# Optimization experiments

Hardware: AMD Instinct MI355X
Metric: run time of the kernel (lower is better)

## Reference

```python
import math
import jax
import jax.numpy as jnp
from jax import lax
import numpy as np

D_MODEL = 1024
BATCH = 8
SEQ = 2048
DEPTH = 2

CTX_LEN = 256
GRID_W = 64
MIX_WIDTH = D_MODEL
LRU_WIDTH = MIX_WIDTH // 2
LRU_BLOCK = 64
LRU_HEADS = LRU_WIDTH // LRU_BLOCK
LRU_C = 8.0
SSD_INNER = MIX_WIDTH - LRU_WIDTH
SSD_HEAD_DIM = 64
SSD_HEADS = SSD_INNER // SSD_HEAD_DIM
SSD_GROUPS = 2
SSD_HPG = SSD_HEADS // SSD_GROUPS
SSD_STATE = 128
SSD_CHUNK = 128
SSD_XBC = SSD_INNER + 2 * SSD_GROUPS * SSD_STATE
SSD_DT = 2 * SSD_HEADS
CONV_K = 4
CONV_LEFT = 1
D_FF = 4 * D_MODEL
N_SCAN_COLS = LRU_WIDTH + SSD_XBC + SSD_DT
N_IN_COLS = N_SCAN_COLS + LRU_WIDTH + SSD_INNER
N_MOD = 6
EPS = 1e-6


def _rmsnorm(x, g):
    xf = x.astype(jnp.float32)
    y = xf * lax.rsqrt(jnp.mean(xf * xf, axis=-1, keepdims=True) + EPS)
    return (y * g.astype(jnp.float32)).astype(x.dtype)


def _modulate(h, shift, scale):
    return h * (1.0 + scale) + shift


def _sq_relu_mlp(h, w1, w2):
    return jnp.square(jax.nn.relu(h @ w1)) @ w2


def _dwconv(u, w, b):
    y = lax.conv_general_dilated(
        u, w[:, None, :].astype(u.dtype), window_strides=(1,),
        padding=[(CONV_LEFT, CONV_K - 1 - CONV_LEFT)],
        dimension_numbers=('NWC', 'WIO', 'NWC'), feature_group_count=u.shape[-1])
    return y + b.astype(u.dtype)


def _to_col_major(t, rows):
    b, l, ch = t.shape
    return t.reshape(b, rows, GRID_W, ch).swapaxes(1, 2).reshape(b, l, ch)


def _from_col_major(t, rows):
    b, l, ch = t.shape
    return t.reshape(b, GRID_W, rows, ch).swapaxes(1, 2).reshape(b, l, ch)


def _flip(t, d):
    return jnp.flip(t, axis=1) if d else t


def _compose(left, right):
    return left[0] * right[0], right[0] * left[1] + right[1]


def _linear_scan(a, b, h0):
    a_cum, h = lax.associative_scan(_compose, (a, b), axis=1)
    if h0 is None:
        return h
    return h + a_cum * h0[:, None]


def _lru_coeffs(u, wa, ba, wx, bx, lam):
    bsz, ln, _ = u.shape
    uf = u.astype(jnp.float32)
    ub = uf.reshape(bsz, ln, LRU_HEADS, LRU_BLOCK)
    r = jax.nn.sigmoid(jnp.einsum('blhi,hij->blhj', ub, wa.astype(jnp.float32)).reshape(bsz, ln, LRU_WIDTH) + ba.astype(jnp.float32))
    i = jax.nn.sigmoid(jnp.einsum('blhi,hij->blhj', ub, wx.astype(jnp.float32)).reshape(bsz, ln, LRU_WIDTH) + bx.astype(jnp.float32))
    log_a = -LRU_C * r * jax.nn.softplus(-lam.astype(jnp.float32))
    return jnp.exp(log_a), jnp.sqrt(-jnp.expm1(2.0 * log_a)) * (i * uf)


def _rglru_bidir(u_ctx, u_lat, wa, ba, wx, bx, lam, need_ctx_out):
    ys_ctx, ys_lat = [], []
    for d in range(2):
        a, b = _lru_coeffs(_flip(u_ctx, d), wa[d], ba[d], wx[d], bx[d], lam[d])
        h_ctx = _linear_scan(a, b, None)
        a, b = _lru_coeffs(_flip(u_lat, d), wa[d], ba[d], wx[d], bx[d], lam[d])
        h_lat = _linear_scan(a, b, h_ctx[:, -1])
        ys_lat.append(_flip(h_lat, d))
        if need_ctx_out:
            ys_ctx.append(_flip(h_ctx, d))
    y_ctx = ys_ctx[0] + ys_ctx[1] if need_ctx_out else None
    return y_ctx, ys_lat[0] + ys_lat[1]


def _ssd_chunked(x, log_a, bm, cm, h0, want_y, want_final):
    bsz, ln = x.shape[0], x.shape[1]
    nc = ln // SSD_CHUNK
    X = x.reshape(bsz, nc, SSD_CHUNK, SSD_GROUPS, SSD_HPG, SSD_HEAD_DIM)
    A = log_a.reshape(bsz, nc, SSD_CHUNK, SSD_GROUPS, SSD_HPG)
    Bc = bm.reshape(bsz, nc, SSD_CHUNK, SSD_GROUPS, SSD_STATE)
    Cc = cm.reshape(bsz, nc, SSD_CHUNK, SSD_GROUPS, SSD_STATE)
    a_cs = jnp.cumsum(A, axis=2)
    a_last = a_cs[:, :, -1]
    states = jnp.einsum('bclgn,bclge,bclgep->bcgepn', Bc, jnp.exp(a_last[:, :, None] - a_cs), X)
    chunk_cum = jnp.cumsum(jnp.pad(a_last, ((0, 0), (1, 0), (0, 0), (0, 0))), axis=1)
    row_idx = np.arange(0 if want_y else nc, nc + 1 if want_final else nc)
    if h0 is None:
        col_idx = np.arange(1, nc + 1)
        states_all = states
    else:
        col_idx = np.arange(0, nc + 1)
        h0g = h0.reshape(bsz, SSD_GROUPS, SSD_HPG, SSD_HEAD_DIM, SSD_STATE)
        states_all = jnp.concatenate([h0g[:, None], states], axis=1)
    seg = chunk_cum[:, row_idx][:, :, None] - chunk_cum[:, col_idx][:, None, :]
    cmask = (row_idx[:, None] >= col_idx[None, :])[None, :, :, None, None]
    decay_chunk = jnp.exp(jnp.where(cmask, seg, -jnp.inf))
    new_states = jnp.einsum('bzkge,bkgepn->bzgepn', decay_chunk, states_all)
    final = new_states[:, -1].reshape(bsz, SSD_HEADS, SSD_HEAD_DIM, SSD_STATE) if want_final else None
    y = None
    if want_y:
        prev = new_states[:, :nc]
        seg_in = a_cs[:, :, :, None] - a_cs[:, :, None, :]
        tri = np.tril(np.ones((SSD_CHUNK, SSD_CHUNK), dtype=bool))[None, None, :, :, None, None]
        l_mat = jnp.exp(jnp.where(tri, seg_in, -jnp.inf))
        cb = jnp.einsum('bclgn,bcsgn->bclsg', Cc, Bc)
        y_diag = jnp.einsum('bclsg,bclsge,bcsgep->bclgep', cb, l_mat, X)
        y_off = jnp.einsum('bclgn,bcgepn,bclge->bclgep', Cc, prev, jnp.exp(a_cs))
        y = (y_diag + y_off).reshape(bsz, ln, SSD_HEADS, SSD_HEAD_DIM)
    return y, final


def _ssd_unpack(xbc, dtr):
    bsz, ln, _ = xbc.shape
    xs, bm, cm = jnp.split(xbc.astype(jnp.float32), [SSD_INNER, SSD_INNER + SSD_GROUPS * SSD_STATE], axis=-1)
    return (xs.reshape(bsz, ln, SSD_HEADS, SSD_HEAD_DIM),
            bm.reshape(bsz, ln, SSD_GROUPS, SSD_STATE),
            cm.reshape(bsz, ln, SSD_GROUPS, SSD_STATE),
            dtr.astype(jnp.float32).reshape(bsz, ln, 2, SSD_HEADS))


def _ssd_bidir(xbc_c, dt_c, xbc_l, dt_l, dt_bias, a_log, d_skip, need_ctx_out):
    xs_c, b_c, cm_c, dtr_c = _ssd_unpack(xbc_c, dt_c)
    xs_l, b_l, cm_l, dtr_l = _ssd_unpack(xbc_l, dt_l)

    def drive(xs, dtr, d):
        dt = jax.nn.softplus(dtr[:, :, d] + dt_bias[d].astype(jnp.float32))
        return xs * dt[..., None], dt * (-jnp.exp(a_log[d].astype(jnp.float32)))

    ys_ctx, ys_lat = [], []
    for d in range(2):
        xc, ac = drive(xs_c, dtr_c, d)
        yc, hc = _ssd_chunked(_flip(xc, d), _flip(ac, d), _flip(b_c, d), _flip(cm_c, d), None, need_ctx_out, True)
        xl, al = drive(xs_l, dtr_l, d)
        yl, _ = _ssd_chunked(_flip(xl, d), _flip(al, d), _flip(b_l, d), _flip(cm_l, d), hc, True, False)
        ys_lat.append(_flip(yl, d))
        if need_ctx_out:
            ys_ctx.append(_flip(yc, d))
    skip = d_skip.astype(jnp.float32)[:, None]
    y_lat = ys_lat[0] + ys_lat[1] + skip * xs_l
    y_ctx = ys_ctx[0] + ys_ctx[1] + skip * xs_c if need_ctx_out else None
    return y_ctx, y_lat


def _gated_group_rmsnorm(y, z, g):
    yf = y * jax.nn.silu(z.astype(jnp.float32))
    b, l, w = yf.shape
    yg = yf.reshape(b, l, SSD_GROUPS, w // SSD_GROUPS)
    yg = yg * lax.rsqrt(jnp.mean(yg * yg, axis=-1, keepdims=True) + EPS)
    return yg.reshape(b, l, w) * g.astype(jnp.float32)


def _mixer(h_lat, h_ctx, w_in, lru_conv_w, lru_conv_b, lru_wa, lru_ba, lru_wx, lru_bx, lru_lambda,
           ssd_conv_w, ssd_conv_b, ssd_dt_bias, ssd_a_log, ssd_d, ssd_norm_g, w_out, need_ctx_out):
    bsz, n_lat, _ = h_lat.shape
    rows = n_lat // GRID_W
    splits = [LRU_WIDTH, LRU_WIDTH + SSD_XBC, N_SCAN_COLS, N_SCAN_COLS + LRU_WIDTH]
    lx_l, xbc_l, dt_l, lg_l, z_l = jnp.split(h_lat @ w_in, splits, axis=-1)
    if need_ctx_out:
        lx_c, xbc_c, dt_c, lg_c, z_c = jnp.split(h_ctx @ w_in, splits, axis=-1)
    else:
        lx_c, xbc_c, dt_c = jnp.split(h_ctx @ w_in[:, :N_SCAN_COLS], splits[:2], axis=-1)

    lru_c, lru_l = _rglru_bidir(_dwconv(lx_c, lru_conv_w, lru_conv_b), _dwconv(lx_l, lru_conv_w, lru_conv_b),
                                lru_wa, lru_ba, lru_wx, lru_bx, lru_lambda, need_ctx_out)

    xbc_l = jax.nn.silu(_dwconv(_to_col_major(xbc_l, rows), ssd_conv_w, ssd_conv_b))
    xbc_c = jax.nn.silu(_dwconv(xbc_c, ssd_conv_w, ssd_conv_b))
    ssd_c, ssd_l = _ssd_bidir(xbc_c, dt_c, xbc_l, _to_col_major(dt_l, rows),
                              ssd_dt_bias, ssd_a_log, ssd_d, need_ctx_out)
    ssd_l = _from_col_major(ssd_l.reshape(bsz, n_lat, SSD_INNER), rows)

    cat_l = jnp.concatenate([lru_l * jax.nn.gelu(lg_l.astype(jnp.float32)),
                             _gated_group_rmsnorm(ssd_l, z_l, ssd_norm_g)], axis=-1)
    out_l = cat_l.astype(h_lat.dtype) @ w_out
    out_c = None
    if need_ctx_out:
        ssd_c = ssd_c.reshape(bsz, h_ctx.shape[1], SSD_INNER)
        cat_c = jnp.concatenate([lru_c * jax.nn.gelu(lg_c.astype(jnp.float32)),
                                 _gated_group_rmsnorm(ssd_c, z_c, ssd_norm_g)], axis=-1)
        out_c = cat_c.astype(h_ctx.dtype) @ w_out
    return out_l, out_c


def setup_inputs(seed: int = 0) -> dict:
    key = jax.random.key(seed)
    ks = jax.random.split(key, 32)

    def nrm(k, shape, scale):
        return jax.random.normal(k, shape, jnp.float32) * scale

    x = nrm(ks[0], (BATCH, SEQ, D_MODEL), 1.0)
    c = nrm(ks[1], (BATCH, D_MODEL), 1.0)
    ctx = nrm(ks[2], (BATCH, CTX_LEN, D_MODEL), 1.0)
    c_ctx = nrm(ks[3], (D_MODEL,), 1.0)
    ada_w = nrm(ks[4], (DEPTH, D_MODEL, N_MOD * D_MODEL), 0.5 * D_MODEL ** -0.5)
    ada_b = nrm(ks[5], (DEPTH, N_MOD * D_MODEL), 0.01)
    norm1_g = 1.0 + nrm(ks[6], (DEPTH, D_MODEL), 0.1)
    norm2_g = 1.0 + nrm(ks[7], (DEPTH, D_MODEL), 0.1)
# ... rest of the reference not shown
```

## Files before the change

kernel.hip:

```cpp
#include <hip/hip_runtime.h>
#include <hip/hip_cooperative_groups.h>
#include <cstdio>
namespace cg = cooperative_groups;

#ifndef ONE_LAUNCH
#define ONE_LAUNCH 1
#endif

#define LAS __attribute__((address_space(3)))
typedef unsigned short bf16_t;
typedef short bf16x8 __attribute__((ext_vector_type(8)));
typedef float f32x4 __attribute__((ext_vector_type(4)));
typedef float f32x2 __attribute__((ext_vector_type(2)));
typedef unsigned u32x4 __attribute__((ext_vector_type(4)));
typedef unsigned u32x2 __attribute__((ext_vector_type(2)));
typedef LAS unsigned char* lptr;

constexpr int D = 1024, NLAT = 16384, NCTXR = 2048, NROW = 18432, NPROJ = 2560, DFF = 4096;
constexpr int NTHREADS = 512;
constexpr int LDS_BYTES = 131072;
constexpr float EPS = 1e-6f;
enum { I_X = 0, I_C, I_CTX, I_CCTX, I_ADAW, I_ADAB, I_N1G, I_N2G, I_WIN, I_LCW, I_LCB, I_LWA, I_LBA, I_LWX, I_LBX, I_LLAM,
       I_SCW, I_SCB, I_SDTB, I_SALOG, I_SD, I_SNG, I_WOUT, I_W1, I_W2, I_FG };

constexpr size_t WT_LAYER = 24117248ull;
constexpr size_t WT_WIN = 0, WT_WOUT = 5242880ull, WT_W1 = 7340032ull, WT_W2 = 15728640ull;
constexpr size_t WS_WT = 0;
constexpr size_t WS_MOD = 48234496ull;
constexpr size_t WS_CTX = 48676864ull;
constexpr size_t WS_H = 57065472ull;
constexpr size_t WS_PROJ = 94814208ull;
constexpr size_t WS_YD = 189186048ull;
constexpr size_t YD_ONE = 18874368ull;
constexpr size_t WS_DT = 264683520ull;
constexpr size_t WS_END = 265863168ull;
constexpr size_t WS_HID = WS_PROJ;

struct Args { const float* in[26]; float* out; unsigned char* ws; int ph_lo, ph_hi; };

__device__ __forceinline__ unsigned pk_bf16(float lo, float hi) { unsigned r; asm("v_cvt_pk_bf16_f32 %0, %1, %2" : "=v"(r) : "v"(lo), "v"(hi)); return r; }
__device__ __forceinline__ bf16_t to_bf16(float x) { return (bf16_t)(pk_bf16(x, 0.f) & 0xffffu); }
__device__ __forceinline__ float bf_lo(unsigned w) { return __uint_as_float(w << 16); }
__device__ __forceinline__ float bf_hi(unsigned w) { return __uint_as_float(w & 0xffff0000u); }
__device__ __forceinline__ float bf1(bf16_t h) { return __uint_as_float(((unsigned)h) << 16); }
__device__ __forceinline__ void unpack8(const u32x4 v, float (&f)[8]) {
    f[0] = bf_lo(v.x); f[1] = bf_hi(v.x); f[2] = bf_lo(v.y); f[3] = bf_hi(v.y);
    f[4] = bf_lo(v.z); f[5] = bf_hi(v.z); f[6] = bf_lo(v.w); f[7] = bf_hi(v.w);
}
__device__ __forceinline__ u32x4 pack8(const float (&f)[8]) {
    u32x4 w; w.x = pk_bf16(f[0], f[1]); w.y = pk_bf16(f[2], f[3]); w.z = pk_bf16(f[4], f[5]); w.w = pk_bf16(f[6], f[7]); return w;
}
__device__ __forceinline__ float sigmoid_f(float x) { return 1.f / (1.f + __expf(-x)); }
__device__ __forceinline__ float silu_f(float x) { return x / (1.f + __expf(-x)); }
__device__ __forceinline__ float softplus_f(float x) { return x > 20.f ? x : log1pf(__expf(x)); }
__device__ __forceinline__ float wave_sum(float v) {
#pragma unroll
    for (int m = 32; m >= 1; m >>= 1) v += __shfl_xor(v, m);
    return v;
}

namespace pg8 {
constexpr int BM = 256, BK = 64, HALF = 128, HTB = HALF * BK * 2, STAGE_BYTES = 8 * HTB, NXCD = 8, WGM = 8;
__device__ __forceinline__ int lds_byte(int r, int c) { const int st = (r >> 4) * 2 + (c >> 5), rr = r & 15, cc = c & 31, ob = rr * 64 + cc * 2; return st * 1024 + (ob ^ (((ob >> 9) & 1) << 5)); }
__device__ __forceinline__ void stage_rc(int b, int& R, int& C) { const int st = b / 1024, sb = b % 1024, swz = sb ^ (((sb >> 9) & 1) << 5); R = (st >> 1) * 16 + swz / 64; C = (st & 1) * 32 + (swz % 64) / 2; }
__device__ __forceinline__ int perm32(int rho) { const int n = rho >> 4, i = rho & 15; return 8 * (i >> 2) + 4 * n + (i & 3); }
struct Unit { int pm, pn; };
struct Gemm { const bf16_t* A; const bf16_t* Bt; int M, N, K; };

struct Order {
    int nN, nlat, nctx, G, c;
    __device__ __forceinline__ void init(int nN_, int nNc, int G_, int c_) { nN = nN_; nlat = 64 * nN_; nctx = 8 * nNc; G = G_; c = c_; }
    __device__ __forceinline__ bool next(int i, Unit& u) const {
        long L = (long)i * G + c;
        if (L < nlat) {
            int wgid = (int)L; { const int q = nlat / NXCD, xcd = wgid % NXCD, off = wgid / NXCD; wgid = xcd * q + off; }
            const int nig = WGM * nN, gid = wgid / nig, fm = gid * WGM;
// ... 131 lines not shown
#pragma unroll
                    for (int n = 0; n < 2; ++n) acc[a][b][m][n] = (f32x4){0.f, 0.f, 0.f, 0.f};
        cur = nxt; cA = nA; cB = nB; ++ui;
    }
    PG8_WAIT_V(0);
    if (wr == 0) PG8_BAR;
    PG8_BAR;
#undef PG8_SA
#undef PG8_SB
#undef PG8_STAGE
#undef PG8_LDA
#undef PG8_LDB
#undef PG8_MMA
#undef PG8_WAIT_V
#undef PG8_WAIT_L
#undef PG8_BAR
#undef PG8_SCHED
}
}

__device__ __forceinline__ void mod_unit(const Args& a, int u, lptr lds, const int tid) {
    LAS float* sl = (LAS float*)lds;
    LAS float* red = sl + 9 * 1024;
    for (int i = tid; i < 9 * 1024; i += NTHREADS) { const int r = i >> 10, k = i & 1023; const float v = r < 8 ? a.in[I_C][r * 1024 + k] : a.in[I_CCTX][k]; sl[i] = silu_f(v); }
    __syncthreads();
    const int l = u / 48, jb = u % 48, col = tid & 127, kq = tid >> 7;
    const float* w = a.in[I_ADAW] + (size_t)l * 1024 * 6144 + jb * 128 + col;
    float acc[9];
#pragma unroll
    for (int r = 0; r < 9; ++r) acc[r] = 0.f;
    for (int k = kq * 256; k < kq * 256 + 256; k += 4) {
        const float w0 = w[(size_t)k * 6144], w1 = w[(size_t)(k + 1) * 6144], w2 = w[(size_t)(k + 2) * 6144], w3 = w[(size_t)(k + 3) * 6144];
#pragma unroll
        for (int r = 0; r < 9; ++r) { const f32x4 s = *(const LAS f32x4*)(sl + r * 1024 + k); acc[r] += s[0] * w0 + s[1] * w1 + s[2] * w2 + s[3] * w3; }
    }
#pragma unroll
    for (int r = 0; r < 9; ++r) red[(kq * 9 + r) * 128 + col] = acc[r];
    __syncthreads();
    float* mod = (float*)(a.ws + WS_MOD);
    if (tid < 128) {
        const float bias = a.in[I_ADAB][l * 6144 + jb * 128 + tid];
#pragma unroll
        for (int r = 0; r < 9; ++r) {
            const float v = (red[(0 * 9 + r) * 128 + tid] + red[(1 * 9 + r) * 128 + tid]) + (red[(2 * 9 + r) * 128 + tid] + red[(3 * 9 + r) * 128 + tid]) + bias;
            mod[(size_t)(l * 9 + r) * 6144 + jb * 128 + tid] = v; }
    }
    __syncthreads();
}
__device__ __forceinline__ void convert_tile(const float* src, int ld, int k0, int c0, bf16_t* dst, int K, int n0, lptr lds, const int tid) {
    LAS float* T = (LAS float*)lds;
    const int r = tid >> 4, c4 = (tid & 15) * 4;
#pragma unroll
    for (int i = 0; i < 2; ++i) { const int row = r + 32 * i; const f32x4 v = *(const f32x4*)(src + (size_t)(k0 + row) * ld + c0 + c4);
        T[row * 65 + c4 + 0] = v[0]; T[row * 65 + c4 + 1] = v[1]; T[row * 65 + c4 + 2] = v[2]; T[row * 65 + c4 + 3] = v[3]; }
    __syncthreads();
    const int n = tid >> 3, k8 = (tid & 7) * 8; float f[8];
#pragma unroll
    for (int e = 0; e < 8; ++e) f[e] = T[(k8 + e) * 65 + n];
    *(u32x4*)(dst + (size_t)(n0 + n) * K + k0 + k8) = pack8(f);
    __syncthreads();
}
__device__ __forceinline__ void phase_prep(const Args& a, lptr lds, const int tid, const int bid) {
    for (int u = bid; u < 96; u += gridDim.x) mod_unit(a, u, lds, tid);
    for (int t = bid; t < 2 * 2944; t += gridDim.x) {
        const int l = t / 2944; int tt = t % 2944;
        const float* src; int ld, c0, K, n0; bf16_t* dst; bf16_t* wt = (bf16_t*)(a.ws + WS_WT + (size_t)l * WT_LAYER);
        if (tt < 384)       { src = a.in[I_WIN] + (size_t)l * 1024 * 2576; ld = 2576; c0 = 0; K = 1024; n0 = 0; dst = wt + WT_WIN / 2; }
        else if (tt < 640)  { tt -= 384; src = a.in[I_WIN] + (size_t)l * 1024 * 2576; ld = 2576; c0 = 1552; K = 1024; n0 = 1536; dst = wt + WT_WIN / 2; }
        else if (tt < 896)  { tt -= 640; src = a.in[I_WOUT] + (size_t)l * 1024 * 1024; ld = 1024; c0 = 0; K = 1024; n0 = 0; dst = wt + WT_WOUT / 2; }
        else if (tt < 1920) { tt -= 896; src = a.in[I_W1] + (size_t)l * 1024 * 4096; ld = 4096; c0 = 0; K = 1024; n0 = 0; dst = wt + WT_W1 / 2; }
        else                { tt -= 1920; src = a.in[I_W2] + (size_t)l * 4096 * 1024; ld = 1024; c0 = 0; K = 4096; n0 = 0; dst = wt + WT_W2 / 2; }
        const int nk = K / 64, kt = tt % nk, ntile = tt / nk;
        convert_tile(src, ld, kt * 64, c0 + ntile * 64, dst, K, n0 + ntile * 64, lds, tid);
    }
}

__device__ __forceinline__ void phase_norm(const Args& a, int l, int which, int nrows, const float* xlat, const float* xctx, lptr lds, const int tid, const int bid) {
    const int lane = tid & 63, wave = tid >> 6;
    const float* g = a.in[which ? I_N2G : I_N1G] + l * 1024;
    const float* mod = (const float*)(a.ws + WS_MOD) + (size_t)l * 9 * 6144 + (which ? 3072 : 0);
    bf16_t* hb = (bf16_t*)(a.ws + WS_H);
    float* dtb = (float*)(a.ws + WS_DT);
    LAS float* Wdt = (LAS float*)lds;
    if (which == 0) {
        const float* win = a.in[I_WIN] + (size_t)l * 1024 * 2576 + 1536;
        for (int i = tid; i < 16384; i += NTHREADS) { const int c = i >> 4, j = i & 15; Wdt[j * 1024 + c] = win[(size_t)c * 2576 + j]; }
        __syncthreads();
    }
    for (int row = bid * 8 + wave; row < nrows; row += gridDim.x * 8) {
        const float* xr = row < NLAT ? xlat + (size_t)row * D : xctx + (size_t)(row - NLAT) * D;
        const float* mr = mod + (size_t)(row < NLAT ? (row >> 11) : 8) * 6144;
        f32x4 v[4]; float ss = 0.f;
#pragma unroll
        for (int i = 0; i < 4; ++i) { v[i] = *(const f32x4*)(xr + lane * 4 + 256 * i); ss += v[i][0] * v[i][0] + v[i][1] * v[i][1] + v[i][2] * v[i][2] + v[i][3] * v[i][3]; }
        ss = wave_sum(ss);
        const float rstd = rsqrtf(ss * (1.f / 1024.f) + EPS);
#pragma unroll
        for (int i = 0; i < 4; ++i) { const int c = lane * 4 + 256 * i;
            const f32x4 gg = *(const f32x4*)(g + c), sh = *(const f32x4*)(mr + c), sc = *(const f32x4*)(mr + 1024 + c);
            v[i] = (v[i] * rstd * gg) * (sc + 1.f) + sh;
            u32x2 w; w.x = pk_bf16(v[i][0], v[i][1]); w.y = pk_bf16(v[i][2], v[i][3]);
            *(u32x2*)(hb + (size_t)row * D + c) = w; }
        if (which == 0) {
            float mine = 0.f;
#pragma unroll
            for (int j = 0; j < 16; ++j) { float acc = 0.f;
#pragma unroll
                for (int i = 0; i < 4; ++i) { const f32x4 w = *(const LAS f32x4*)(Wdt + j * 1024 + lane * 4 + 256 * i); acc += v[i][0] * w[0] + v[i][1] * w[1] + v[i][2] * w[2] + v[i][3] * w[3]; }
                acc = wave_sum(acc); if (lane == j) mine = acc; }
            if (lane < 16) dtb[(size_t)row * 16 + lane] = mine;
        }
    }
}

__device__ __forceinline__ void phase_conv(const Args& a, int l, const int tid, const int bid) {
    const int v = tid & 127, rsub = tid >> 7;
    const bf16_t* proj = (const bf16_t*)(a.ws + WS_PROJ);
    bf16_t* xc = (bf16_t*)(a.ws + WS_H);
    float cw[4][8], cb[8];
    const float* cwp = a.in[I_SCW] + (size_t)l * 4 * 1024 + v * 8; const float* cbp = a.in[I_SCB] + (size_t)l * 1024 + v * 8;
#pragma unroll
    for (int k = 0; k < 4; ++k)
#pragma unroll
        for (int e = 0; e < 8; ++e) cw[k][e] = cwp[k * 1024 + e];
#pragma unroll
    for (int e = 0; e < 8; ++e) cb[e] = cbp[e];
    for (int o = bid * 4 + rsub; o < NROW; o += gridDim.x * 4) {
        float acc[8];
#pragma unroll
        for (int e = 0; e < 8; ++e) acc[e] = cb[e];
        const bool isctx = o >= NLAT; const int b = isctx ? (o - NLAT) >> 8 : o >> 11; const int pos = isctx ? (o - NLAT) & 255 : o & 2047; const int len = isctx ? 256 : 2048;
#pragma unroll
        for (int k = 0; k < 4; ++k) { const int p = pos + k - 1;
            if (p >= 0 && p < len) {
                const size_t srow = isctx ? (size_t)(NLAT + b * 256 + p) : (size_t)(b * 2048 + (p & 31) * 64 + (p >> 5));
                const u32x4 rv = *(const u32x4*)(proj + srow * NPROJ + 512 + v * 8); float f[8]; unpack8(rv, f);
#pragma unroll
                for (int e = 0; e < 8; ++e) acc[e] += cw[k][e] * f[e]; } }
#pragma unroll
        for (int e = 0; e < 8; ++e) acc[e] = silu_f(acc[e]);
        *(u32x4*)(xc + (size_t)o * 1024 + v * 8) = pack8(acc);
    }
}

__device__ __forceinline__ void lru_load(const bf16_t* proj, int st, int b, int d, int head, int tid, u32x4 (&raw)[4]) {
    const bool isctx = st < 4; const int k = isctx ? st : st - 4, nblk = isctx ? 4 : 32, len = isctx ? 256 : 2048, rowbase = isctx ? NLAT + b * 256 : b * 2048;
    const int blk = d ? nblk - 1 - k : k, s = tid >> 3, cg8 = tid & 7; const int pos = d ? blk * 64 + 63 - s : blk * 64 + s;
#pragma unroll
    for (int kk = 0; kk < 4; ++kk) { const int p = pos + kk - 1;
        raw[kk] = (p >= 0 && p < len) ? *(const u32x4*)(proj + (size_t)(rowbase + p) * NPROJ + head * 64 + cg8 * 8) : (u32x4){0u, 0u, 0u, 0u}; }
}
__device__ __forceinline__ void lru_unit(const Args& a, int l, int b, int d, int head, bool ctx_out, lptr lds, const int tid) {
    const int lane = tid & 63, wave = tid >> 6, quad = lane >> 4, r16 = lane & 15;
    LAS bf16_t* WaT = (LAS bf16_t*)lds;
    LAS bf16_t* WxT = WaT + 64 * 72;
    LAS bf16_t* ub = WxT + 64 * 72;
    LAS float* uf = (LAS float*)(lds + 3 * 64 * 72 * 2);
    LAS float* av = uf + 4096; LAS float* bv = av + 4096;
    LAS float* sumA = bv + 4096; LAS float* sumH = sumA + 512; LAS float* carry = sumH + 512;
    const bf16_t* proj = (const bf16_t*)(a.ws + WS_PROJ);
    bf16_t* yout = (bf16_t*)(a.ws + WS_YD + (size_t)d * YD_ONE);
    {
        const float* wa = a.in[I_LWA] + ((((size_t)l * 2 + d) * 8 + head) * 4096); const float* wx = a.in[I_LWX] + ((((size_t)l * 2 + d) * 8 + head) * 4096);
        for (int idx = tid; idx < 4096; idx += NTHREADS) { const int i = idx >> 6, j = idx & 63; WaT[j * 72 + i] = to_bf16(wa[idx]); WxT[j * 72 + i] = to_bf16(wx[idx]); }
// ... 29 lines not shown
#pragma unroll
                for (int e = 0; e < 8; ++e) u[e] += cw[kk][e] * f[e]; }
            const int s = tid >> 3;
            *(LAS f32x4*)(uf + s * 64 + cg8 * 8) = (f32x4){u[0], u[1], u[2], u[3]}; *(LAS f32x4*)(uf + s * 64 + cg8 * 8 + 4) = (f32x4){u[4], u[5], u[6], u[7]};
            *(LAS u32x4*)(ub + s * 72 + cg8 * 8) = pack8(u);
        }
        if (st + 1 < 36) lru_load(proj, st + 1, b, d, head, tid, raw);
        __syncthreads();
#pragma unroll
        for (int q = 0; q < 2; ++q) {
            const int chb = chb0 + q; f32x4 ar = (f32x4){0.f, 0.f, 0.f, 0.f}, ai = ar;
#pragma unroll
            for (int kk = 0; kk < 2; ++kk) {
                const bf16x8 af = *(const LAS bf16x8*)(ub + (tr * 16 + r16) * 72 + kk * 32 + quad * 8);
                const bf16x8 br = *(const LAS bf16x8*)(WaT + (chb * 16 + r16) * 72 + kk * 32 + quad * 8);
                const bf16x8 bi = *(const LAS bf16x8*)(WxT + (chb * 16 + r16) * 72 + kk * 32 + quad * 8);
                ar = __builtin_amdgcn_mfma_f32_16x16x32_bf16(af, br, ar, 0, 0, 0);
                ai = __builtin_amdgcn_mfma_f32_16x16x32_bf16(af, bi, ai, 0, 0, 0);
            }
            const int ch = chb * 16 + r16;
#pragma unroll
            for (int j = 0; j < 4; ++j) { const int s = tr * 16 + quad * 4 + j;
                const float r = sigmoid_f(ar[j] + ba_v[q]), ii = sigmoid_f(ai[j] + bx_v[q]);
                const float la = sp_v[q] * r; const float aa = __expf(la); const float mm = sqrtf(fmaxf(-expm1f(2.f * la), 0.f));
                av[s * 64 + ch] = aa; bv[s * 64 + ch] = mm * ii * uf[s * 64 + ch]; }
        }
        __syncthreads();
        float hl[8], Al[8];
        { float h = 0.f, A = 1.f;
#pragma unroll
            for (int t = 0; t < 8; ++t) { const float aa = av[(wave * 8 + t) * 64 + lane], bb = bv[(wave * 8 + t) * 64 + lane]; h = aa * h + bb; A *= aa; hl[t] = h; Al[t] = A; }
            sumA[wave * 64 + lane] = A; sumH[wave * 64 + lane] = h; }
        __syncthreads();
        float c = carry[(st & 1) * 64 + lane];
#pragma unroll
        for (int q = 0; q < 8; ++q) if (q < wave) c = sumA[q * 64 + lane] * c + sumH[q * 64 + lane];
        const bool store = !isctx || ctx_out;
#pragma unroll
        for (int t = 0; t < 8; ++t) { const float hf = hl[t] + Al[t] * c; const int s = wave * 8 + t; const int pos = d ? blk * 64 + 63 - s : blk * 64 + s;
            if (store) yout[(size_t)(rowbase + pos) * 512 + head * 64 + lane] = to_bf16(hf);
            if (t == 7 && wave == 7) carry[((st + 1) & 1) * 64 + lane] = hf; }
    }
    __syncthreads();
}

__device__ __forceinline__ void ssd_load(const bf16_t* xc, const float* dtb, int st, int b, int d, int h, int tid, u32x4 (&rr)[5], float& dtr) {
    const bool isctx = st < 4; const int k = isctx ? st : st - 4, nblk = isctx ? 4 : 32; const int blk = d ? nblk - 1 - k : k, base = blk * 64;
// ... 82 lines not shown
        __syncthreads();
        { const int tp = wave & 3, tn0 = (wave >> 2) * 4;
#pragma unroll
          for (int q = 0; q < 4; ++q) { u32x2 w; w.x = pk_bf16(Sacc[q][0], Sacc[q][1]); w.y = pk_bf16(Sacc[q][2], Sacc[q][3]); *(LAS u32x2*)(Sb + (tp * 16 + r16) * 136 + (tn0 + q) * 16 + quad * 4) = w; } }
    }
    __syncthreads();
}
__device__ __forceinline__ void phase_scan(const Args& a, int l, lptr lds, const int tid, const int bid) {
    const bool ctx_out = (l == 0);
    for (int u = bid; u < 256; u += gridDim.x) {
        const int kind = u & 1, r = u >> 1, b = r & 7, d = (r >> 3) & 1, hh = r >> 4;
        if (kind == 0) lru_unit(a, l, b, d, hh, ctx_out, lds, tid); else ssd_unit(a, l, b, d, hh, ctx_out, lds, tid);
    }
}

__device__ __forceinline__ void phase_combine(const Args& a, int l, int nrows, const int tid, const int bid) {
    const int lane = tid & 63, wave = tid >> 6, c8 = lane * 8;
    const bf16_t* proj = (const bf16_t*)(a.ws + WS_PROJ);
    const bf16_t* y0 = (const bf16_t*)(a.ws + WS_YD); const bf16_t* y1 = y0 + YD_ONE / 2; const bf16_t* s0 = y1 + YD_ONE / 2; const bf16_t* s1 = s0 + YD_ONE / 2;
    bf16_t* cat = (bf16_t*)(a.ws + WS_H);
    float gn[8];
#pragma unroll
    for (int e = 0; e < 8; ++e) gn[e] = a.in[I_SNG][l * 512 + c8 + e];
    for (int row = bid * 8 + wave; row < nrows; row += gridDim.x * 8) {
        const u32x4 va = *(const u32x4*)(y0 + (size_t)row * 512 + c8), vb = *(const u32x4*)(y1 + (size_t)row * 512 + c8), vg = *(const u32x4*)(proj + (size_t)row * NPROJ + 1536 + c8);
        const u32x4 vs0 = *(const u32x4*)(s0 + (size_t)row * 512 + c8), vs1 = *(const u32x4*)(s1 + (size_t)row * 512 + c8), vz = *(const u32x4*)(proj + (size_t)row * NPROJ + 2048 + c8);
        float fa[8], fb[8], fg[8], o[8];
        unpack8(va, fa); unpack8(vb, fb); unpack8(vg, fg);
#pragma unroll
        for (int e = 0; e < 8; ++e) { const float x = fg[e]; const float t = 1.5957691216057308f * (x + 0.044715f * x * x * x); o[e] = (fa[e] + fb[e]) * (x * sigmoid_f(t)); }
        *(u32x4*)(cat + (size_t)row * D + c8) = pack8(o);
        unpack8(vs0, fa); unpack8(vs1, fb); unpack8(vz, fg);
        float ss = 0.f;
#pragma unroll
        for (int e = 0; e < 8; ++e) { o[e] = (fa[e] + fb[e]) * silu_f(fg[e]); ss += o[e] * o[e]; }
#pragma unroll
        for (int m = 16; m >= 1; m >>= 1) ss += __shfl_xor(ss, m);
        const float rs = rsqrtf(ss * (1.f / 256.f) + EPS);
#pragma unroll
        for (int e = 0; e < 8; ++e) o[e] = o[e] * rs * gn[e];
        *(u32x4*)(cat + (size_t)row * D + 512 + c8) = pack8(o);
    }
}

__device__ __forceinline__ void phase_final(const Args& a, const int tid, const int bid) {
    const int lane = tid & 63, wave = tid >> 6;
    const float* g = a.in[I_FG];
    for (int row = bid * 8 + wave; row < NLAT; row += gridDim.x * 8) {
        float* xr = a.out + (size_t)row * D; f32x4 v[4]; float ss = 0.f;
#pragma unroll
        for (int i = 0; i < 4; ++i) { v[i] = *(const f32x4*)(xr + lane * 4 + 256 * i); ss += v[i][0] * v[i][0] + v[i][1] * v[i][1] + v[i][2] * v[i][2] + v[i][3] * v[i][3]; }
        ss = wave_sum(ss);
        const float rstd = rsqrtf(ss * (1.f / 1024.f) + EPS);
#pragma unroll
        for (int i = 0; i < 4; ++i) { const f32x4 gg = *(const f32x4*)(g + lane * 4 + 256 * i); *(f32x4*)(xr + lane * 4 + 256 * i) = v[i] * rstd * gg; }
    }
}

constexpr int NPHASE = 20;
__global__ void __launch_bounds__(NTHREADS, 2) mk_fwd(Args a) {
    extern __shared__ __attribute__((aligned(16))) unsigned char lds_raw[];
    lptr lds = (lptr)lds_raw;
    cg::grid_group grid = cg::this_grid();
    const int G = gridDim.x;
    for (int ph = a.ph_lo; ph < a.ph_hi; ++ph) {
        if (ph > a.ph_lo) grid.sync();
        int tid = threadIdx.x, bid = blockIdx.x;
        asm volatile("" : "+v"(tid)); asm volatile("" : "+s"(bid));
        if (ph == 0) { phase_prep(a, lds, tid, bid); continue; }
        if (ph == 19) { phase_final(a, tid, bid); continue; }
        const int l = (ph - 1) / 9, s = (ph - 1) % 9;
        float* ctxres = (float*)(a.ws + WS_CTX);
        const bool orig = (l == 0 && s <= 5);
        const float* xlat = orig ? a.in[I_X] : a.out;
        const float* xctx = orig ? a.in[I_CTX] : ctxres;
        bf16_t* wt = (bf16_t*)(a.ws + WS_WT + (size_t)l * WT_LAYER);
        bf16_t* hb = (bf16_t*)(a.ws + WS_H);
        const float* mod = (const float*)(a.ws + WS_MOD) + (size_t)l * 9 * 6144;
        switch (s) {
        case 0: phase_norm(a, l, 0, NROW, xlat, xctx, lds, tid, bid); break;
        case 1: { pg8::Gemm g{hb, wt + WT_WIN / 2, NROW, NPROJ, D}; pg8::Order S; S.init(10, l == 0 ? 10 : 6, G, bid);
                  pg8::EpiBf16<0> E{(bf16_t*)(a.ws + WS_PROJ), NPROJ}; pg8::gemm_phase(lds, g, S, E, tid); } break;
        case 2: phase_conv(a, l, tid, bid); break;
        case 3: phase_scan(a, l, lds, tid, bid); break;
        case 4: phase_combine(a, l, l == 0 ? NROW : NLAT, tid, bid); break;
        case 5: { pg8::Gemm g{hb, wt + WT_WOUT / 2, NROW, D, D}; pg8::Order S; S.init(4, l == 0 ? 4 : 0, G, bid);
                  pg8::EpiGate E{xlat, a.out, xctx, ctxres, mod + 2048}; pg8::gemm_phase(lds, g, S, E, tid); } break;
        case 6: phase_norm(a, l, 1, l == 0 ? NROW : NLAT, a.out, ctxres, lds, tid, bid); break;
        case 7: { pg8::Gemm g{hb, wt + WT_W1 / 2, NROW, DFF, D}; pg8::Order S; S.init(16, l == 0 ? 16 : 0, G, bid);
                  pg8::EpiBf16<1> E{(bf16_t*)(a.ws + WS_HID), DFF}; pg8::gemm_phase(lds, g, S, E, tid); } break;
        case 8: { pg8::Gemm g{(const bf16_t*)(a.ws + WS_HID), wt + WT_W2 / 2, NROW, D, DFF}; pg8::Order S; S.init(4, l == 0 ? 4 : 0, G, bid);
                  pg8::EpiGate E{a.out, a.out, ctxres, ctxres, mod + 5120}; pg8::gemm_phase(lds, g, S, E, tid); } break;
        }
        __syncthreads();
// ... 28 lines not shown
```

Measured before the change: 2.211 ms.

## Batch rows per wave for memory-level parallelism across prep, norm, conv, combine, final phases

Several elementwise phases (norm, conv, combine, final) now load three or four rows per wave before computing, so more global loads are in flight at once. Weight conversion in the prep phase batches four tiles per iteration, and the adaLN mod GEMM is re-tiled to 64 columns with 8 k-splits. The dt projection replaces 16 wave reductions with one butterfly reduce16, sigmoid/silu use the hardware reciprocal, and expm1 in the RG-LRU scan becomes a polynomial. A PROBE_S macro is also added to insert a duplicate phase for timing experiments; it is off by default. The changes raise register pressure, and the Taylor approximation of expm1 may lose accuracy for large arguments.

```diff
diff --git a/kernel.hip b/kernel.hip
--- a/kernel.hip
+++ b/kernel.hip
@@ -7,6 +7,9 @@
 #define ONE_LAUNCH 1
 #endif
 
+#ifndef PROBE_S
+#define PROBE_S -1
+#endif
 #define LAS __attribute__((address_space(3)))
 typedef unsigned short bf16_t;
 typedef short bf16x8 __attribute__((ext_vector_type(8)));
@@ -50,8 +53,19 @@
 __device__ __forceinline__ u32x4 pack8(const float (&f)[8]) {
     u32x4 w; w.x = pk_bf16(f[0], f[1]); w.y = pk_bf16(f[2], f[3]); w.z = pk_bf16(f[4], f[5]); w.w = pk_bf16(f[6], f[7]); return w;
 }
-__device__ __forceinline__ float sigmoid_f(float x) { return 1.f / (1.f + __expf(-x)); }
-__device__ __forceinline__ float silu_f(float x) { return x / (1.f + __expf(-x)); }
+__device__ __forceinline__ float sigmoid_f(float x) { return __builtin_amdgcn_rcpf(1.f + __expf(-x)); }
+__device__ __forceinline__ float silu_f(float x) { return x * __builtin_amdgcn_rcpf(1.f + __expf(-x)); }
+__device__ __forceinline__ float reduce16(const float (&p)[16], int lane) {
+    const bool b5 = lane & 32, b4 = lane & 16, b3 = lane & 8, b2 = lane & 4; float q8[8], q4[4], q2[2];
+#pragma unroll
+    for (int k = 0; k < 8; ++k) { const float keep = b5 ? p[k + 8] : p[k], send = b5 ? p[k] : p[k + 8]; q8[k] = keep + __shfl_xor(send, 32); }
+#pragma unroll
+    for (int k = 0; k < 4; ++k) { const float keep = b4 ? q8[k + 4] : q8[k], send = b4 ? q8[k] : q8[k + 4]; q4[k] = keep + __shfl_xor(send, 16); }
+#pragma unroll
+    for (int k = 0; k < 2; ++k) { const float keep = b3 ? q4[k + 2] : q4[k], send = b3 ? q4[k] : q4[k + 2]; q2[k] = keep + __shfl_xor(send, 8); }
+    const float keep = b2 ? q2[1] : q2[0], send = b2 ? q2[0] : q2[1]; float v = keep + __shfl_xor(send, 4);
+    v += __shfl_xor(v, 2); v += __shfl_xor(v, 1); return v;
+}
 __device__ __forceinline__ float softplus_f(float x) { return x > 20.f ? x : log1pf(__expf(x)); }
 __device__ __forceinline__ float wave_sum(float v) {
 #pragma unroll
@@ -229,56 +243,72 @@
 __device__ __forceinline__ void mod_unit(const Args& a, int u, lptr lds, const int tid) {
     LAS float* sl = (LAS float*)lds;
     LAS float* red = sl + 9 * 1024;
-    for (int i = tid; i < 9 * 1024; i += NTHREADS) { const int r = i >> 10, k = i & 1023; const float v = r < 8 ? a.in[I_C][r * 1024 + k] : a.in[I_CCTX][k]; sl[i] = silu_f(v); }
+    for (int i = tid; i < 9 * 1024; i += NTHREADS) { const int r = i >> 10, k = i & 1023; const float v = r < 8 ? a.in[I_C][r * 1024 + k] : a.in[I_CCTX][k]; sl[i] = v / (1.f + __expf(-v)); }
     __syncthreads();
-    const int l = u / 48, jb = u % 48, col = tid & 127, kq = tid >> 7;
-    const float* w = a.in[I_ADAW] + (size_t)l * 1024 * 6144 + jb * 128 + col;
+    const int l = u / 96, jb = u % 96, col = tid & 63, kq = tid >> 6;
+    const float* w = a.in[I_ADAW] + (size_t)l * 1024 * 6144 + jb * 64 + col;
     float acc[9];
 #pragma unroll
     for (int r = 0; r < 9; ++r) acc[r] = 0.f;
-    for (int k = kq * 256; k < kq * 256 + 256; k += 4) {
-        const float w0 = w[(size_t)k * 6144], w1 = w[(size_t)(k + 1) * 6144], w2 = w[(size_t)(k + 2) * 6144], w3 = w[(size_t)(k + 3) * 6144];
-#pragma unroll
-        for (int r = 0; r < 9; ++r) { const f32x4 s = *(const LAS f32x4*)(sl + r * 1024 + k); acc[r] += s[0] * w0 + s[1] * w1 + s[2] * w2 + s[3] * w3; }
-    }
-#pragma unroll
-    for (int r = 0; r < 9; ++r) red[(kq * 9 + r) * 128 + col] = acc[r];
+    for (int k = kq * 128; k < kq * 128 + 128; k += 16) {
+        float wv[16];
+#pragma unroll
+        for (int e = 0; e < 16; ++e) wv[e] = w[(size_t)(k + e) * 6144];
+#pragma unroll
+        for (int r = 0; r < 9; ++r)
+#pragma unroll
+            for (int e4 = 0; e4 < 4; ++e4) { const f32x4 sv = *(const LAS f32x4*)(sl + r * 1024 + k + e4 * 4); acc[r] += sv[0] * wv[e4 * 4] + sv[1] * wv[e4 * 4 + 1] + sv[2] * wv[e4 * 4 + 2] + sv[3] * wv[e4 * 4 + 3]; }
+    }
+#pragma unroll
+    for (int r = 0; r < 9; ++r) red[(kq * 9 + r) * 64 + col] = acc[r];
     __syncthreads();
     float* mod = (float*)(a.ws + WS_MOD);
-    if (tid < 128) {
-        const float bias = a.in[I_ADAB][l * 6144 + jb * 128 + tid];
-#pragma unroll
-        for (int r = 0; r < 9; ++r) {
-            const float v = (red[(0 * 9 + r) * 128 + tid] + red[(1 * 9 + r) * 128 + tid]) + (red[(2 * 9 + r) * 128 + tid] + red[(3 * 9 + r) * 128 + tid]) + bias;
-            mod[(size_t)(l * 9 + r) * 6144 + jb * 128 + tid] = v; }
+    if (tid < 64) {
+        const float bias = a.in[I_ADAB][l * 6144 + jb * 64 + tid];
+#pragma unroll
+        for (int r = 0; r < 9; ++r) { float v = bias;
+#pragma unroll
+            for (int q = 0; q < 8; ++q) v += red[(q * 9 + r) * 64 + tid];
+            mod[(size_t)(l * 9 + r) * 6144 + jb * 64 + tid] = v; }
     }
     __syncthreads();
 }
-__device__ __forceinline__ void convert_tile(const float* src, int ld, int k0, int c0, bf16_t* dst, int K, int n0, lptr lds, const int tid) {
+struct CvtTile { const float* src; bf16_t* dst; int ld, K; };
+__device__ __forceinline__ CvtTile cvt_decode(const Args& a, int t) {
+    const int l = t / 2944; int tt = t % 2944;
+    const float* src; int ld, c0, K, n0; bf16_t* dst; bf16_t* wt = (bf16_t*)(a.ws + WS_WT + (size_t)l * WT_LAYER);
+    if (tt < 384)       { src = a.in[I_WIN] + (size_t)l * 1024 * 2576; ld = 2576; c0 = 0; K = 1024; n0 = 0; dst = wt + WT_WIN / 2; }
+    else if (tt < 640)  { tt -= 384; src = a.in[I_WIN] + (size_t)l * 1024 * 2576; ld = 2576; c0 = 1552; K = 1024; n0 = 1536; dst = wt + WT_WIN / 2; }
+    else if (tt < 896)  { tt -= 640; src = a.in[I_WOUT] + (size_t)l * 1024 * 1024; ld = 1024; c0 = 0; K = 1024; n0 = 0; dst = wt + WT_WOUT / 2; }
+    else if (tt < 1920) { tt -= 896; src = a.in[I_W1] + (size_t)l * 1024 * 4096; ld = 4096; c0 = 0; K = 1024; n0 = 0; dst = wt + WT_W1 / 2; }
+    else                { tt -= 1920; src = a.in[I_W2] + (size_t)l * 4096 * 1024; ld = 1024; c0 = 0; K = 4096; n0 = 0; dst = wt + WT_W2 / 2; }
+    const int nk = K / 64, kt = tt % nk, ntile = tt / nk;
+    CvtTile c; c.src = src + (size_t)(kt * 64) * ld + c0 + ntile * 64; c.dst = dst + (size_t)(n0 + ntile * 64) * K + kt * 64; c.ld = ld; c.K = K; return c;
+}
+__device__ __forceinline__ void phase_prep(const Args& a, lptr lds, const int tid, const int bid) {
+    for (int u = bid; u < 192; u += gridDim.x) mod_unit(a, u, lds, tid);
     LAS float* T = (LAS float*)lds;
-    const int r = tid >> 4, c4 = (tid & 15) * 4;
-#pragma unroll
-    for (int i = 0; i < 2; ++i) { const int row = r + 32 * i; const f32x4 v = *(const f32x4*)(src + (size_t)(k0 + row) * ld + c0 + c4);
-        T[row * 65 + c4 + 0] = v[0]; T[row * 65 + c4 + 1] = v[1]; T[row * 65 + c4 + 2] = v[2]; T[row * 65 + c4 + 3] = v[3]; }
-    __syncthreads();
-    const int n = tid >> 3, k8 = (tid & 7) * 8; float f[8];
-#pragma unroll
-    for (int e = 0; e < 8; ++e) f[e] = T[(k8 + e) * 65 + n];
-    *(u32x4*)(dst + (size_t)(n0 + n) * K + k0 + k8) = pack8(f);
-    __syncthreads();
-}
-__device__ __forceinline__ void phase_prep(const Args& a, lptr lds, const int tid, const int bid) {
-    for (int u = bid; u < 96; u += gridDim.x) mod_unit(a, u, lds, tid);
-    for (int t = bid; t < 2 * 2944; t += gridDim.x) {
-        const int l = t / 2944; int tt = t % 2944;
-        const float* src; int ld, c0, K, n0; bf16_t* dst; bf16_t* wt = (bf16_t*)(a.ws + WS_WT + (size_t)l * WT_LAYER);
-        if (tt < 384)       { src = a.in[I_WIN] + (size_t)l * 1024 * 2576; ld = 2576; c0 = 0; K = 1024; n0 = 0; dst = wt + WT_WIN / 2; }
-        else if (tt < 640)  { tt -= 384; src = a.in[I_WIN] + (size_t)l * 1024 * 2576; ld = 2576; c0 = 1552; K = 1024; n0 = 1536; dst = wt + WT_WIN / 2; }
-        else if (tt < 896)  { tt -= 640; src = a.in[I_WOUT] + (size_t)l * 1024 * 1024; ld = 1024; c0 = 0; K = 1024; n0 = 0; dst = wt + WT_WOUT / 2; }
-        else if (tt < 1920) { tt -= 896; src = a.in[I_W1] + (size_t)l * 1024 * 4096; ld = 4096; c0 = 0; K = 1024; n0 = 0; dst = wt + WT_W1 / 2; }
-        else                { tt -= 1920; src = a.in[I_W2] + (size_t)l * 4096 * 1024; ld = 1024; c0 = 0; K = 4096; n0 = 0; dst = wt + WT_W2 / 2; }
-        const int nk = K / 64, kt = tt % nk, ntile = tt / nk;
-        convert_tile(src, ld, kt * 64, c0 + ntile * 64, dst, K, n0 + ntile * 64, lds, tid);
+    const int G = gridDim.x, r = tid >> 4, c4 = (tid & 15) * 4, n = tid >> 3, k8 = (tid & 7) * 8;
+    for (int t0 = bid; t0 < 2 * 2944; t0 += 4 * G) {
+        f32x4 ldv[4][2];
+#pragma unroll
+        for (int q = 0; q < 4; ++q) { const int t = t0 + q * G;
+            if (t < 2 * 2944) { const CvtTile c = cvt_decode(a, t);
+#pragma unroll
+                for (int i = 0; i < 2; ++i) ldv[q][i] = *(const f32x4*)(c.src + (size_t)(r + 32 * i) * c.ld + c4); }
+            else { ldv[q][0] = (f32x4){0.f, 0.f, 0.f, 0.f}; ldv[q][1] = ldv[q][0]; } }
+#pragma unroll
+        for (int q = 0; q < 4; ++q)
+#pragma unroll
+            for (int i = 0; i < 2; ++i) { LAS float* tp = T + q * 4160 + (r + 32 * i) * 65 + c4; tp[0] = ldv[q][i][0]; tp[1] = ldv[q][i][1]; tp[2] = ldv[q][i][2]; tp[3] = ldv[q][i][3]; }
+        __syncthreads();
+#pragma unroll
+        for (int q = 0; q < 4; ++q) { const int t = t0 + q * G;
+            if (t < 2 * 2944) { const CvtTile c = cvt_decode(a, t); float f[8];
+#pragma unroll
+                for (int e = 0; e < 8; ++e) f[e] = T[q * 4160 + (k8 + e) * 65 + n];
+                *(u32x4*)(c.dst + (size_t)n * c.K + k8) = pack8(f); } }
+        __syncthreads();
     }
 }
 
@@ -291,31 +321,44 @@
     LAS float* Wdt = (LAS float*)lds;
     if (which == 0) {
         const float* win = a.in[I_WIN] + (size_t)l * 1024 * 2576 + 1536;
-        for (int i = tid; i < 16384; i += NTHREADS) { const int c = i >> 4, j = i & 15; Wdt[j * 1024 + c] = win[(size_t)c * 2576 + j]; }
-        __syncthreads();
-    }
-    for (int row = bid * 8 + wave; row < nrows; row += gridDim.x * 8) {
-        const float* xr = row < NLAT ? xlat + (size_t)row * D : xctx + (size_t)(row - NLAT) * D;
-        const float* mr = mod + (size_t)(row < NLAT ? (row >> 11) : 8) * 6144;
-        f32x4 v[4]; float ss = 0.f;
-#pragma unroll
-        for (int i = 0; i < 4; ++i) { v[i] = *(const f32x4*)(xr + lane * 4 + 256 * i); ss += v[i][0] * v[i][0] + v[i][1] * v[i][1] + v[i][2] * v[i][2] + v[i][3] * v[i][3]; }
-        ss = wave_sum(ss);
-        const float rstd = rsqrtf(ss * (1.f / 1024.f) + EPS);
-#pragma unroll
-        for (int i = 0; i < 4; ++i) { const int c = lane * 4 + 256 * i;
-            const f32x4 gg = *(const f32x4*)(g + c), sh = *(const f32x4*)(mr + c), sc = *(const f32x4*)(mr + 1024 + c);
-            v[i] = (v[i] * rstd * gg) * (sc + 1.f) + sh;
-            u32x2 w; w.x = pk_bf16(v[i][0], v[i][1]); w.y = pk_bf16(v[i][2], v[i][3]);
-            *(u32x2*)(hb + (size_t)row * D + c) = w; }
+        for (int i = tid; i < 4096; i += NTHREADS) { const int c = i >> 2, j4 = (i & 3) * 4; const f32x4 w = *(const f32x4*)(win + (size_t)c * 2576 + j4);
+            Wdt[(j4 + 0) * 1024 + c] = w[0]; Wdt[(j4 + 1) * 1024 + c] = w[1]; Wdt[(j4 + 2) * 1024 + c] = w[2]; Wdt[(j4 + 3) * 1024 + c] = w[3]; }
+        __syncthreads();
+    }
+    const int GW = gridDim.x * 8, gw = bid * 8 + wave;
+    for (int r0 = gw; r0 < nrows; r0 += 3 * GW) {
+        f32x4 v[3][4]; float rstd[3];
+#pragma unroll
+        for (int r = 0; r < 3; ++r) { const int row = r0 + r * GW, rr = row < nrows ? row : r0;
+            const float* xr = rr < NLAT ? xlat + (size_t)rr * D : xctx + (size_t)(rr - NLAT) * D;
+#pragma unroll
+            for (int i = 0; i < 4; ++i) v[r][i] = *(const f32x4*)(xr + lane * 4 + 256 * i); }
+#pragma unroll
+        for (int r = 0; r < 3; ++r) { float ss = 0.f;
+#pragma unroll
+            for (int i = 0; i < 4; ++i) ss += v[r][i][0] * v[r][i][0] + v[r][i][1] * v[r][i][1] + v[r][i][2] * v[r][i][2] + v[r][i][3] * v[r][i][3];
+            ss = wave_sum(ss); rstd[r] = rsqrtf(ss * (1.f / 1024.f) + EPS); }
+#pragma unroll
+        for (int r = 0; r < 3; ++r) { const int row = r0 + r * GW, rr = row < nrows ? row : r0;
+            const float* mr = mod + (size_t)(rr < NLAT ? (rr >> 11) : 8) * 6144;
+#pragma unroll
+            for (int i = 0; i < 4; ++i) { const int c = lane * 4 + 256 * i;
+                const f32x4 gg = *(const f32x4*)(g + c), sh = *(const f32x4*)(mr + c), sc = *(const f32x4*)(mr + 1024 + c);
+                v[r][i] = (v[r][i] * rstd[r] * gg) * (sc + 1.f) + sh;
+                u32x2 w; w.x = pk_bf16(v[r][i][0], v[r][i][1]); w.y = pk_bf16(v[r][i][2], v[r][i][3]);
+                if (row < nrows) *(u32x2*)(hb + (size_t)row * D + c) = w; } }
         if (which == 0) {
-            float mine = 0.f;
-#pragma unroll
-            for (int j = 0; j < 16; ++j) { float acc = 0.f;
-#pragma unroll
-                for (int i = 0; i < 4; ++i) { const f32x4 w = *(const LAS f32x4*)(Wdt + j * 1024 + lane * 4 + 256 * i); acc += v[i][0] * w[0] + v[i][1] * w[1] + v[i][2] * w[2] + v[i][3] * w[3]; }
-                acc = wave_sum(acc); if (lane == j) mine = acc; }
-            if (lane < 16) dtb[(size_t)row * 16 + lane] = mine;
+            const int jidx = ((lane >> 5) & 1) * 8 + ((lane >> 4) & 1) * 4 + ((lane >> 3) & 1) * 2 + ((lane >> 2) & 1);
+#pragma unroll
+            for (int r = 0; r < 3; ++r) { const int row = r0 + r * GW; float p[16];
+#pragma unroll
+                for (int j = 0; j < 16; ++j) { float acc = 0.f;
+#pragma unroll
+                    for (int i = 0; i < 4; ++i) { const f32x4 w = *(const LAS f32x4*)(Wdt + j * 1024 + lane * 4 + 256 * i); acc += v[r][i][0] * w[0] + v[r][i][1] * w[1] + v[r][i][2] * w[2] + v[r][i][3] * w[3]; }
+                    p[j] = acc; }
+                const float val = reduce16(p, lane);
+                if ((lane & 3) == 0 && row < nrows) dtb[(size_t)row * 16 + jidx] = val;
+                asm volatile("" ::: "memory"); }
         }
     }
 }
@@ -332,21 +375,28 @@
         for (int e = 0; e < 8; ++e) cw[k][e] = cwp[k * 1024 + e];
 #pragma unroll
     for (int e = 0; e < 8; ++e) cb[e] = cbp[e];
-    for (int o = bid * 4 + rsub; o < NROW; o += gridDim.x * 4) {
-        float acc[8];
-#pragma unroll
-        for (int e = 0; e < 8; ++e) acc[e] = cb[e];
-        const bool isctx = o >= NLAT; const int b = isctx ? (o - NLAT) >> 8 : o >> 11; const int pos = isctx ? (o - NLAT) & 255 : o & 2047; const int len = isctx ? 256 : 2048;
-#pragma unroll
-        for (int k = 0; k < 4; ++k) { const int p = pos + k - 1;
-            if (p >= 0 && p < len) {
-                const size_t srow = isctx ? (size_t)(NLAT + b * 256 + p) : (size_t)(b * 2048 + (p & 31) * 64 + (p >> 5));
-                const u32x4 rv = *(const u32x4*)(proj + srow * NPROJ + 512 + v * 8); float f[8]; unpack8(rv, f);
-#pragma unroll
-                for (int e = 0; e < 8; ++e) acc[e] += cw[k][e] * f[e]; } }
-#pragma unroll
-        for (int e = 0; e < 8; ++e) acc[e] = silu_f(acc[e]);
-        *(u32x4*)(xc + (size_t)o * 1024 + v * 8) = pack8(acc);
+    const int step = gridDim.x * 4;
+    for (int o0 = bid * 4 + rsub; o0 < NROW; o0 += 3 * step) {
+        u32x4 rv[3][4];
+#pragma unroll
+        for (int r = 0; r < 3; ++r) { const int oo = o0 + r * step, o = oo < NROW ? oo : o0;
+            const bool isctx = o >= NLAT; const int b = isctx ? (o - NLAT) >> 8 : o >> 11; const int pos = isctx ? (o - NLAT) & 255 : o & 2047; const int len = isctx ? 256 : 2048;
+#pragma unroll
+            for (int k = 0; k < 4; ++k) { const int p = pos + k - 1;
+                if (p >= 0 && p < len) { const size_t srow = isctx ? (size_t)(NLAT + b * 256 + p) : (size_t)(b * 2048 + (p & 31) * 64 + (p >> 5));
+                    rv[r][k] = *(const u32x4*)(proj + srow * NPROJ + 512 + v * 8); }
+                else rv[r][k] = (u32x4){0u, 0u, 0u, 0u}; } }
+#pragma unroll
+        for (int r = 0; r < 3; ++r) { const int oo = o0 + r * step; float acc[8];
+#pragma unroll
+            for (int e = 0; e < 8; ++e) acc[e] = cb[e];
+#pragma unroll
+            for (int k = 0; k < 4; ++k) { float f[8]; unpack8(rv[r][k], f);
+#pragma unroll
+                for (int e = 0; e < 8; ++e) acc[e] += cw[k][e] * f[e]; }
+#pragma unroll
+            for (int e = 0; e < 8; ++e) acc[e] = silu_f(acc[e]);
+            if (oo < NROW) *(u32x4*)(xc + (size_t)oo * 1024 + v * 8) = pack8(acc); }
     }
 }
 
@@ -422,7 +472,8 @@
 #pragma unroll
             for (int j = 0; j < 4; ++j) { const int s = tr * 16 + quad * 4 + j;
                 const float r = sigmoid_f(ar[j] + ba_v[q]), ii = sigmoid_f(ai[j] + bx_v[q]);
-                const float la = sp_v[q] * r; const float aa = __expf(la); const float mm = sqrtf(fmaxf(-expm1f(2.f * la), 0.f));
+                const float la = sp_v[q] * r; const float aa = __expf(la); const float x2 = 2.f * la;
+                const float mm = __builtin_amdgcn_sqrtf(fmaxf(-x2 * (1.f + x2 * (0.5f + x2 * (0.16666667f + x2 * (0.041666668f + x2 * (0.0083333338f + x2 * 0.0013888889f))))), 0.f));
                 av[s * 64 + ch] = aa; bv[s * 64 + ch] = mm * ii * uf[s * 64 + ch]; }
         }
         __syncthreads();
@@ -551,42 +602,57 @@
     float gn[8];
 #pragma unroll
     for (int e = 0; e < 8; ++e) gn[e] = a.in[I_SNG][l * 512 + c8 + e];
-    for (int row = bid * 8 + wave; row < nrows; row += gridDim.x * 8) {
-        const u32x4 va = *(const u32x4*)(y0 + (size_t)row * 512 + c8), vb = *(const u32x4*)(y1 + (size_t)row * 512 + c8), vg = *(const u32x4*)(proj + (size_t)row * NPROJ + 1536 + c8);
-        const u32x4 vs0 = *(const u32x4*)(s0 + (size_t)row * 512 + c8), vs1 = *(const u32x4*)(s1 + (size_t)row * 512 + c8), vz = *(const u32x4*)(proj + (size_t)row * NPROJ + 2048 + c8);
-        float fa[8], fb[8], fg[8], o[8];
-        unpack8(va, fa); unpack8(vb, fb); unpack8(vg, fg);
-#pragma unroll
-        for (int e = 0; e < 8; ++e) { const float x = fg[e]; const float t = 1.5957691216057308f * (x + 0.044715f * x * x * x); o[e] = (fa[e] + fb[e]) * (x * sigmoid_f(t)); }
-        *(u32x4*)(cat + (size_t)row * D + c8) = pack8(o);
-        unpack8(vs0, fa); unpack8(vs1, fb); unpack8(vz, fg);
-        float ss = 0.f;
-#pragma unroll
-        for (int e = 0; e < 8; ++e) { o[e] = (fa[e] + fb[e]) * silu_f(fg[e]); ss += o[e] * o[e]; }
-#pragma unroll
-        for (int m = 16; m >= 1; m >>= 1) ss += __shfl_xor(ss, m);
-        const float rs = rsqrtf(ss * (1.f / 256.f) + EPS);
-#pragma unroll
-        for (int e = 0; e < 8; ++e) o[e] = o[e] * rs * gn[e];
-        *(u32x4*)(cat + (size_t)row * D + 512 + c8) = pack8(o);
+    const int GW = gridDim.x * 8, gw = bid * 8 + wave;
+    for (int r0 = gw; r0 < nrows; r0 += 3 * GW) {
+        u32x4 va[3], vb[3], vg[3], vs0[3], vs1[3], vz[3];
+#pragma unroll
+        for (int r = 0; r < 3; ++r) { const int row = r0 + r * GW; const size_t rr = row < nrows ? row : r0;
+            va[r] = *(const u32x4*)(y0 + rr * 512 + c8); vb[r] = *(const u32x4*)(y1 + rr * 512 + c8); vg[r] = *(const u32x4*)(proj + rr * NPROJ + 1536 + c8);
+            vs0[r] = *(const u32x4*)(s0 + rr * 512 + c8); vs1[r] = *(const u32x4*)(s1 + rr * 512 + c8); vz[r] = *(const u32x4*)(proj + rr * NPROJ + 2048 + c8); }
+#pragma unroll
+        for (int r = 0; r < 3; ++r) { const int row = r0 + r * GW; const bool ok = row < nrows;
+            float fa[8], fb[8], fg[8], o[8];
+            unpack8(va[r], fa); unpack8(vb[r], fb); unpack8(vg[r], fg);
+#pragma unroll
+            for (int e = 0; e < 8; ++e) { const float x = fg[e]; const float t = 1.5957691216057308f * (x + 0.044715f * x * x * x); o[e] = (fa[e] + fb[e]) * (x * sigmoid_f(t)); }
+            if (ok) *(u32x4*)(cat + (size_t)row * D + c8) = pack8(o);
+            unpack8(vs0[r], fa); unpack8(vs1[r], fb); unpack8(vz[r], fg);
+            float ss = 0.f;
+#pragma unroll
+            for (int e = 0; e < 8; ++e) { o[e] = (fa[e] + fb[e]) * silu_f(fg[e]); ss += o[e] * o[e]; }
+#pragma unroll
+            for (int m = 16; m >= 1; m >>= 1) ss += __shfl_xor(ss, m);
+            const float rs = rsqrtf(ss * (1.f / 256.f) + EPS);
+#pragma unroll
+            for (int e = 0; e < 8; ++e) o[e] = o[e] * rs * gn[e];
+            if (ok) *(u32x4*)(cat + (size_t)row * D + 512 + c8) = pack8(o); }
     }
 }
 
 __device__ __forceinline__ void phase_final(const Args& a, const int tid, const int bid) {
     const int lane = tid & 63, wave = tid >> 6;
     const float* g = a.in[I_FG];
-    for (int row = bid * 8 + wave; row < NLAT; row += gridDim.x * 8) {
-        float* xr = a.out + (size_t)row * D; f32x4 v[4]; float ss = 0.f;
-#pragma unroll
-        for (int i = 0; i < 4; ++i) { v[i] = *(const f32x4*)(xr + lane * 4 + 256 * i); ss += v[i][0] * v[i][0] + v[i][1] * v[i][1] + v[i][2] * v[i][2] + v[i][3] * v[i][3]; }
-        ss = wave_sum(ss);
-        const float rstd = rsqrtf(ss * (1.f / 1024.f) + EPS);
-#pragma unroll
-        for (int i = 0; i < 4; ++i) { const f32x4 gg = *(const f32x4*)(g + lane * 4 + 256 * i); *(f32x4*)(xr + lane * 4 + 256 * i) = v[i] * rstd * gg; }
-    }
-}
-
-constexpr int NPHASE = 20;
+    const int GW = gridDim.x * 8, gw = bid * 8 + wave;
+    for (int r0 = gw; r0 < NLAT; r0 += 4 * GW) {
+        f32x4 v[4][4];
+#pragma unroll
+        for (int r = 0; r < 4; ++r) { const int row = r0 + r * GW, rr = row < NLAT ? row : r0; const float* xr = a.out + (size_t)rr * D;
+#pragma unroll
+            for (int i = 0; i < 4; ++i) v[r][i] = *(const f32x4*)(xr + lane * 4 + 256 * i); }
+#pragma unroll
+        for (int r = 0; r < 4; ++r) { const int row = r0 + r * GW; float ss = 0.f;
+#pragma unroll
+            for (int i = 0; i < 4; ++i) ss += v[r][i][0] * v[r][i][0] + v[r][i][1] * v[r][i][1] + v[r][i][2] * v[r][i][2] + v[r][i][3] * v[r][i][3];
+            ss = wave_sum(ss); const float rstd = rsqrtf(ss * (1.f / 1024.f) + EPS);
+            if (row < NLAT) {
+#pragma unroll
+                for (int i = 0; i < 4; ++i) { const f32x4 gg = *(const f32x4*)(g + lane * 4 + 256 * i); *(f32x4*)(a.out + (size_t)row * D + lane * 4 + 256 * i) = v[r][i] * rstd * gg; } } }
+    }
+}
+
+constexpr int PER_LAYER = (PROBE_S >= 0 && PROBE_S < 9) ? 10 : 9;
+constexpr int NPRE = (PROBE_S == 9) ? 2 : 1;
+constexpr int NPHASE = NPRE + 2 * PER_LAYER + 1;
 __global__ void __launch_bounds__(NTHREADS, 2) mk_fwd(Args a) {
     extern __shared__ __attribute__((aligned(16))) unsigned char lds_raw[];
     lptr lds = (lptr)lds_raw;
@@ -596,9 +662,9 @@
         if (ph > a.ph_lo) grid.sync();
         int tid = threadIdx.x, bid = blockIdx.x;
         asm volatile("" : "+v"(tid)); asm volatile("" : "+s"(bid));
-        if (ph == 0) { phase_prep(a, lds, tid, bid); continue; }
-        if (ph == 19) { phase_final(a, tid, bid); continue; }
-        const int l = (ph - 1) / 9, s = (ph - 1) % 9;
+        if (ph < NPRE) { phase_prep(a, lds, tid, bid); continue; }
+        if (ph == NPHASE - 1) { phase_final(a, tid, bid); continue; }
+        const int l = (ph - NPRE) / PER_LAYER, j = (ph - NPRE) % PER_LAYER, s = (PER_LAYER == 10 && j > PROBE_S) ? j - 1 : j;
         float* ctxres = (float*)(a.ws + WS_CTX);
         const bool orig = (l == 0 && s <= 5);
         const float* xlat = orig ? a.in[I_X] : a.out;
```

After: 2.088 ms. 1.06x faster.
